# Kernel tuning notes

Measured on AMD Instinct MI355X. Metric: run time of the kernel, lower is better.

Reference implementation:

```python
"""Hybrid bidirectional encoder trunk: 2 layers with sandwich RMSNorm.

Layer 0 (even): one combined input projection D_MODEL -> 1536 columns split into
  mixer A (chunked gMLP spatial gating, 4 head groups x 128 ch, u/v halves) and
  mixer B (multi-scale centred mean pooling minus identity, 4 channel groups x 128 ch,
  windows 2/4/8/16), outputs concatenated (1024) -> one output projection.
Layer 1 (odd): mixer C, gated short convolution y = W_out(B * conv3(C * h)).
Every layer is followed by a dense SwiGLU FFN. Each sub-layer: x + RMSNorm_post(f(RMSNorm_pre(x))).

Inputs:  x_prompt (BATCH, SEQ, D_MODEL), x_sample (DEC_BATCH, DEC_SEQ, D_MODEL), weights.
Outputs: (y_prompt (BATCH, SEQ, D_MODEL), y_sample (DEC_BATCH, DEC_SEQ, D_MODEL)).
"""
import jax, jax.numpy as jnp
from jax import lax

D_MODEL = 1024
BATCH = 8
SEQ = 4096
DEPTH = 2
DEC_BATCH = 4
DEC_SEQ = 4096

CHUNK = 128
A_HEADS = 4
A_HEAD_DIM = 128
A_WIDTH = A_HEADS * A_HEAD_DIM
B_WINDOWS = (2, 4, 8, 16)
B_GROUPS = len(B_WINDOWS)
B_GROUP_DIM = 128
B_WIDTH = B_GROUPS * B_GROUP_DIM
AB_IN = 2 * A_WIDTH + B_WIDTH
AB_OUT = A_WIDTH + B_WIDTH
C_WIDTH = D_MODEL
CONV_W = 3
D_FF = -(-8 * D_MODEL // (3 * 256)) * 256
N_AB_LAYERS = (DEPTH + 1) // 2
N_C_LAYERS = DEPTH // 2
EPS = 1e-6


def rmsnorm(x, g):
    xf = x.astype(jnp.float32)
    y = xf * lax.rsqrt(jnp.mean(xf * xf, axis=-1, keepdims=True) + EPS)
    return (y * g.astype(jnp.float32)).astype(x.dtype)


def chunk_spatial_gate(u, v, g_v, w_s, b_s):
    bn, s, _ = v.shape
    n_c = s // CHUNK
    vf = v.reshape(bn, n_c, CHUNK, A_HEADS, A_HEAD_DIM).astype(jnp.float32)
    mu = jnp.mean(vf, axis=-1, keepdims=True)
    var = jnp.mean(jnp.square(vf - mu), axis=-1, keepdims=True)
    vn = ((vf - mu) * lax.rsqrt(var + EPS) * g_v.reshape(A_HEADS, A_HEAD_DIM).astype(jnp.float32)).astype(v.dtype)
    mixed = jnp.einsum('hpq,bcqhd->bcphd', w_s, vn) + jnp.transpose(b_s)[:, :, None]
    return u * mixed.reshape(bn, s, A_WIDTH)


def multiscale_pool(z, w_pool, pool_scale):
    s = z.shape[1]
    pos = jnp.arange(s)
    outs = []
    for gi, w in enumerate(B_WINDOWS):
        h = w // 2
        zg = z[..., gi * B_GROUP_DIM:(gi + 1) * B_GROUP_DIM].astype(jnp.float32)
        cs = jnp.cumsum(jnp.pad(zg, ((0, 0), (h + 1, h), (0, 0))), axis=1)
        win_sum = cs[:, w:w + s] - cs[:, 0:s]
        count = (jnp.minimum(pos + h, s) - jnp.maximum(pos - h, 0)).astype(jnp.float32)
        r = (win_sum / count[None, :, None] - zg).astype(z.dtype)
        outs.append(jnp.einsum('bsc,cd->bsd', r, w_pool[gi]))
    return jnp.concatenate(outs, axis=-1) * pool_scale


def mixer_ab(x, w_in, g_v, w_s, b_s, w_pool, pool_scale, w_out):
    hcomb = jnp.einsum('bsd,de->bse', x, w_in)
    u = jax.nn.gelu(hcomb[..., :A_WIDTH])
    v = jax.nn.gelu(hcomb[..., A_WIDTH:2 * A_WIDTH])
    z = hcomb[..., 2 * A_WIDTH:]
    a = chunk_spatial_gate(u, v, g_v, w_s, b_s)
    b = multiscale_pool(z, w_pool, pool_scale)
    return jnp.einsum('bse,ed->bsd', jnp.concatenate([a, b], axis=-1), w_out)


def mixer_c(x, w_in, conv_w, w_out):
    s = x.shape[1]
    hcomb = jnp.einsum('bsd,de->bse', x, w_in)
    gate_b = hcomb[..., :C_WIDTH]
    gate_c = hcomb[..., C_WIDTH:2 * C_WIDTH]
    hv = hcomb[..., 2 * C_WIDTH:]
    t = jnp.pad(gate_c * hv, ((0, 0), (1, 1), (0, 0)))
    conv = t[:, 0:s] * conv_w[0] + t[:, 1:s + 1] * conv_w[1] + t[:, 2:s + 2] * conv_w[2]
    return jnp.einsum('bse,ed->bsd', gate_b * conv, w_out)


def swiglu(x, w_gate, w_up, w_down):
    hg = jnp.einsum('bsd,df->bsf', x, w_gate)
    hu = jnp.einsum('bsd,df->bsf', x, w_up)
    return jnp.einsum('bsf,fd->bsd', jax.nn.silu(hg) * hu, w_down)


def trunk(x, norm_g, ab_w_in, ab_v_norm_g, ab_w_spatial, ab_b_spatial, ab_w_pool,
          ab_pool_scale, ab_w_out, c_w_in, c_conv_w, c_w_out, ffn_w_gate, ffn_w_up, ffn_w_down):
    for layer in range(DEPTH):
        g = norm_g[layer]
        h = rmsnorm(x, g[0])
        i = layer // 2
        if layer % 2 == 0:
            h = mixer_ab(h, ab_w_in[i], ab_v_norm_g[i], ab_w_spatial[i], ab_b_spatial[i],
                         ab_w_pool[i], ab_pool_scale[i], ab_w_out[i])
        else:
            h = mixer_c(h, c_w_in[i], c_conv_w[i], c_w_out[i])
        x = x + rmsnorm(h, g[1])
        h = swiglu(rmsnorm(x, g[2]), ffn_w_gate[layer], ffn_w_up[layer], ffn_w_down[layer])
        x = x + rmsnorm(h, g[3])
    return x


def setup_inputs(seed: int = 0) -> dict:
    key = jax.random.key(seed)
    ks = jax.random.split(key, 17)
    f32 = jnp.float32
    nrm = lambda k, shape, scale: jax.random.normal(k, shape, f32) * scale
    return {
        "x_prompt": jax.random.normal(ks[0], (BATCH, SEQ, D_MODEL), f32),
        "x_sample": jax.random.normal(ks[1], (DEC_BATCH, DEC_SEQ, D_MODEL), f32),
        "norm_g": 1.0 + nrm(ks[2], (DEPTH, 4, D_MODEL), 0.02),
        "ab_w_in": nrm(ks[3], (N_AB_LAYERS, D_MODEL, AB_IN), D_MODEL ** -0.5),
        "ab_v_norm_g": 1.0 + nrm(ks[4], (N_AB_LAYERS, A_WIDTH), 0.02),
        "ab_w_spatial": nrm(ks[5], (N_AB_LAYERS, A_HEADS, CHUNK, CHUNK), CHUNK ** -0.5),
        "ab_b_spatial": 1.0 + nrm(ks[6], (N_AB_LAYERS, A_HEADS, CHUNK), 0.02),
        "ab_w_pool": nrm(ks[7], (N_AB_LAYERS, B_GROUPS, B_GROUP_DIM, B_GROUP_DIM), B_GROUP_DIM ** -0.5),
        "ab_pool_scale": 1.0 + nrm(ks[8], (N_AB_LAYERS, B_WIDTH), 0.02),
        "ab_w_out": nrm(ks[9], (N_AB_LAYERS, AB_OUT, D_MODEL), AB_OUT ** -0.5),
        "c_w_in": nrm(ks[10], (N_C_LAYERS, D_MODEL, 3 * C_WIDTH), D_MODEL ** -0.5),
        "c_conv_w": nrm(ks[11], (N_C_LAYERS, CONV_W, C_WIDTH), CONV_W ** -0.5),
        "c_w_out": nrm(ks[12], (N_C_LAYERS, C_WIDTH, D_MODEL), C_WIDTH ** -0.5),
        "ffn_w_gate": nrm(ks[13], (DEPTH, D_MODEL, D_FF), D_MODEL ** -0.5),
        "ffn_w_up": nrm(ks[14], (DEPTH, D_MODEL, D_FF), D_MODEL ** -0.5),
        "ffn_w_down": nrm(ks[15], (DEPTH, D_FF, D_MODEL), D_FF ** -0.5),
    }


def reference(x_prompt, x_sample, norm_g, ab_w_in, ab_v_norm_g, ab_w_spatial, ab_b_spatial,
              ab_w_pool, ab_pool_scale, ab_w_out, c_w_in, c_conv_w, c_w_out,
              ffn_w_gate, ffn_w_up, ffn_w_down):
    y_prompt = trunk(x_prompt, norm_g, ab_w_in, ab_v_norm_g, ab_w_spatial, ab_b_spatial, ab_w_pool,
                     ab_pool_scale, ab_w_out, c_w_in, c_conv_w, c_w_out, ffn_w_gate, ffn_w_up, ffn_w_down)
    y_sample = trunk(x_sample, norm_g, ab_w_in, ab_v_norm_g, ab_w_spatial, ab_b_spatial, ab_w_pool,
                     ab_pool_scale, ab_w_out, c_w_in, c_conv_w, c_w_out, ffn_w_gate, ffn_w_up, ffn_w_down)
    return (y_prompt, y_sample)
```

## Files before the change

### kernel.hip

```cpp
#include <hip/hip_runtime.h>
#include <hip/hip_cooperative_groups.h>
#include <cstdio>
#include <cstdint>
namespace cg = cooperative_groups;

namespace pg8 {
#define PG8_LAS __attribute__((address_space(3)))
typedef unsigned short bf16_t;
typedef short bf16x8 __attribute__((ext_vector_type(8)));
typedef float f32x4 __attribute__((ext_vector_type(4)));
typedef unsigned u32x4 __attribute__((ext_vector_type(4)));
typedef unsigned u32x2 __attribute__((ext_vector_type(2)));
constexpr int BM = 256, BK = 64, HALF = 128, HTB = HALF * BK * 2  , STAGE_BYTES = 8 * HTB, NXCD = 8, WGM = 8;

__host__ __device__ __forceinline__ int lds_byte(int r, int c) { const int st = (r >> 4) * 2 + (c >> 5), rr = r & 15, cc = c & 31, ob = rr * 64 + cc * 2; return st * 1024 + (ob ^ (((ob >> 9) & 1) << 5)); }
__host__ __device__ __forceinline__ void stage_rc(int b, int& R, int& C) { const int st = b / 1024, sb = b % 1024, swz = sb ^ (((sb >> 9) & 1) << 5); R = (st >> 1) * 16 + swz / 64; C = (st & 1) * 32 + (swz % 64) / 2; }
__host__ __device__ __forceinline__ int perm32(int rho) { const int n = rho >> 4, i = rho & 15; return 8 * (i >> 2) + 4 * n + (i & 3); }

struct Unit { int pm, pn; };
struct Gemm { const bf16_t* A; const bf16_t* Bt; int M, N, K; };

struct StaticOrder {
    int nM, nN, nwg, G, c;
    __host__ __device__ void init(int M, int N, int G_, int c_) { nM = M / BM; nN = N / BM; nwg = nM * nN; G = G_; c = c_; }
    __host__ __device__ bool next(int i, Unit& u) const {
        const long L = (long)i * G + c; if (L >= nwg) return false;
        int wgid = (int)L; { const int q = nwg / NXCD, r = nwg % NXCD, xcd = wgid % NXCD, off = wgid / NXCD; wgid = (xcd < r ? xcd * (q + 1) : r * (q + 1) + (xcd - r) * q) + off; }
        const int nig = WGM * nN, gid = wgid / nig, fm = gid * WGM, gsz = (nM - fm) < WGM ? (nM - fm) : WGM;
        u.pm = fm + ((wgid % nig) % gsz); u.pn = (wgid % nig) / gsz; return true;
    }
    __device__ __forceinline__ void a_ready(const Unit&) const {}
    __device__ __forceinline__ void done(const Unit&) const {}
};

__device__ __forceinline__ unsigned cvt_pk_bf16(float lo, float hi) { unsigned r; asm volatile("v_cvt_pk_bf16_f32 %0, %1, %2" : "=v"(r) : "v"(lo), "v"(hi)); return r; }
__device__ __forceinline__ u32x4 pack8(const f32x4 v0, const f32x4 v1) { u32x4 w; w.x = cvt_pk_bf16(v0[0], v0[1]); w.y = cvt_pk_bf16(v0[2], v0[3]); w.z = cvt_pk_bf16(v1[0], v1[1]); w.w = cvt_pk_bf16(v1[2], v1[3]); return w; }
__device__ __forceinline__ float gelu_tanh(float x) { const float t = x * (1.0f + 0.044715f * x * x) * (-2.302208198f); return x * __builtin_amdgcn_rcpf(1.0f + __builtin_amdgcn_exp2f(t)); }
__device__ __forceinline__ float silu_f(float x) { return x * __builtin_amdgcn_rcpf(1.0f + __builtin_amdgcn_exp2f(x * (-1.4426950409f))); }
__device__ __forceinline__ f32x4 gelu4(const f32x4 v) { return (f32x4){gelu_tanh(v[0]), gelu_tanh(v[1]), gelu_tanh(v[2]), gelu_tanh(v[3])}; }
__device__ __forceinline__ f32x4 silu4(const f32x4 v) { return (f32x4){silu_f(v[0]), silu_f(v[1]), silu_f(v[2]), silu_f(v[3])}; }

struct EpiAct {
    static constexpr bool PERM = true, AFTER_DRAIN = false;
    bf16_t* O; int ldc; int n_act;
    __device__ __forceinline__ void operator()(const f32x4 (&acc)[2][2][4][2], const Unit& u, int wr, int wc, int fr, int fq) const {
        const int row0 = u.pm * BM + wr * 64 + fr, col0 = u.pn * BM + wc * 32 + 8 * fq; const bool act = u.pn < n_act;
#pragma unroll
        for (int ai = 0; ai < 2; ++ai)
#pragma unroll
            for (int m = 0; m < 4; ++m) { bf16_t* rowp = O + (size_t)(row0 + ai * HALF + m * 16) * ldc + col0;
#pragma unroll
                for (int bj = 0; bj < 2; ++bj) { f32x4 v0 = acc[ai][bj][m][0], v1 = acc[ai][bj][m][1];
                    if (act) { v0 = gelu4(v0); v1 = gelu4(v1); }
                    *(u32x4*)(rowp + bj * HALF) = pack8(v0, v1); } }
    }
};
struct EpiStats {
    static constexpr bool PERM = true, AFTER_DRAIN = false;
    bf16_t* O; float* part;
    __device__ __forceinline__ void operator()(const f32x4 (&acc)[2][2][4][2], const Unit& u, int wr, int wc, int fr, int fq) const {
        const int row0 = u.pm * BM + wr * 64 + fr, col0 = u.pn * BM + wc * 32 + 8 * fq;
#pragma unroll
        for (int ai = 0; ai < 2; ++ai)
#pragma unroll
            for (int m = 0; m < 4; ++m) { const int row = row0 + ai * HALF + m * 16; bf16_t* rowp = O + (size_t)row * 1024 + col0; float s = 0.f;
#pragma unroll
                for (int bj = 0; bj < 2; ++bj) { const f32x4 v0 = acc[ai][bj][m][0], v1 = acc[ai][bj][m][1];
                    s += (v0[0] * v0[0] + v0[1] * v0[1]) + (v0[2] * v0[2] + v0[3] * v0[3]) + (v1[0] * v1[0] + v1[1] * v1[1]) + (v1[2] * v1[2] + v1[3] * v1[3]);
                    *(u32x4*)(rowp + bj * HALF) = pack8(v0, v1); }
                s += __shfl_xor(s, 16); s += __shfl_xor(s, 32);
                if (fq == 0) part[(size_t)row * 16 + u.pn * 4 + wc] = s; }
    }
};
struct EpiSwiglu {
    static constexpr bool PERM = true, AFTER_DRAIN = false;
    bf16_t* O; int ldc;
    __device__ __forceinline__ void operator()(const f32x4 (&acc)[2][2][4][2], const Unit& u, int wr, int wc, int fr, int fq) const {
        const int row0 = u.pm * BM + wr * 64 + fr, col0 = u.pn * HALF + wc * 32 + 8 * fq;
#pragma unroll
        for (int ai = 0; ai < 2; ++ai)
#pragma unroll
            for (int m = 0; m < 4; ++m) { bf16_t* rowp = O + (size_t)(row0 + ai * HALF + m * 16) * ldc + col0;
                const f32x4 v0 = silu4(acc[ai][0][m][0]) * acc[ai][1][m][0], v1 = silu4(acc[ai][0][m][1]) * acc[ai][1][m][1];
                *(u32x4*)rowp = pack8(v0, v1); }
    }
};
struct EpiMulSplit {
    static constexpr bool PERM = true, AFTER_DRAIN = false;
    bf16_t* T; bf16_t* GB;
    __device__ __forceinline__ void operator()(const f32x4 (&acc)[2][2][4][2], const Unit& u, int wr, int wc, int fr, int fq) const {
        const int row0 = u.pm * BM + wr * 64 + fr;
        if (u.pn < 8) { const int col0 = u.pn * HALF + wc * 32 + 8 * fq;
#pragma unroll
            for (int ai = 0; ai < 2; ++ai)
#pragma unroll
                for (int m = 0; m < 4; ++m) { bf16_t* rowp = T + (size_t)(row0 + ai * HALF + m * 16) * 1024 + col0;
                    *(u32x4*)rowp = pack8(acc[ai][0][m][0] * acc[ai][1][m][0], acc[ai][0][m][1] * acc[ai][1][m][1]); }
        } else { const int col0 = (u.pn - 8) * BM + wc * 32 + 8 * fq;
#pragma unroll
            for (int ai = 0; ai < 2; ++ai)
#pragma unroll
                for (int m = 0; m < 4; ++m) { bf16_t* rowp = GB + (size_t)(row0 + ai * HALF + m * 16) * 1024 + col0;
#pragma unroll
                    for (int bj = 0; bj < 2; ++bj) *(u32x4*)(rowp + bj * HALF) = pack8(acc[ai][bj][m][0], acc[ai][bj][m][1]); }
        }
    }
};

template <class Epi, class Sched, bool ALIGN_EPI = false, bool SP2 = false>
__device__ __forceinline__ void gemm_phase(PG8_LAS unsigned char* lds, const Gemm g, const Sched& S, const Epi& E) {
    const int tid = threadIdx.x, wid = __builtin_amdgcn_readfirstlane(tid >> 6), lane = tid & 63, wr = wid >> 2, wc = wid & 3, fr = lane & 15, fq = lane >> 4;
    const int K = g.K, nt = K / BK;
    unsigned voffA[2], voffB[2];
#pragma unroll
    for (int i = 0; i < 2; ++i) { int R, C; stage_rc(tid * 16 + i * 8192, R, C); const int Rb = Epi::PERM ? ((R & ~31) + perm32(R & 31)) : R;
        voffA[i] = (unsigned)(R * K + C) * 2u; voffB[i] = (unsigned)(Rb * K + C) * 2u; }
    const size_t kstep = (size_t)(BK * 2);
    const size_t hstep = (size_t)HALF * K * 2;
    const size_t tstep = 2 * hstep;
    const unsigned ldsw = (unsigned)wid * 1024u;
    const int aoff = lds_byte(wr * 64 + fr, fq * 8), boff = lds_byte(wc * 32 + fr, fq * 8);
#define PG8_SA(b, h) (((b) * 2 + (h)) * HTB)
#define PG8_SB(b, h) ((4 + (b) * 2 + (h)) * HTB)
#define PG8_STAGE(bufoff, gbase, voff) do { _Pragma("unroll") for (int _i = 0; _i < 2; ++_i) \
        __builtin_amdgcn_global_load_lds((const unsigned*)((const char*)(gbase) + (voff)[_i]), (PG8_LAS unsigned*)(lds + (bufoff) + ldsw + _i * 8192), 16, 0, 0); } while (0)
#define PG8_LDA(dst, b, h) do { _Pragma("unroll") for (int m = 0; m < 4; ++m) _Pragma("unroll") for (int k = 0; k < 2; ++k) dst[m][k] = *(const PG8_LAS bf16x8*)(lds + PG8_SA(b, h) + aoff + m * 2048 + k * 1024); } while (0)
#define PG8_LDB(dst, b, h) do { _Pragma("unroll") for (int n = 0; n < 2; ++n) _Pragma("unroll") for (int k = 0; k < 2; ++k) dst[n][k] = *(const PG8_LAS bf16x8*)(lds + PG8_SB(b, h) + boff + n * 2048 + k * 1024); } while (0)
#define PG8_MMA(ai, bj, At, Bt) do { __builtin_amdgcn_s_setprio(1); _Pragma("unroll") for (int m = 0; m < 4; ++m) _Pragma("unroll") for (int n = 0; n < 2; ++n) _Pragma("unroll") for (int k = 0; k < 2; ++k) \
        acc[ai][bj][m][n] = __builtin_amdgcn_mfma_f32_16x16x32_bf16(Bt[n][k], At[m][k], acc[ai][bj][m][n], 0, 0, 0); __builtin_amdgcn_s_setprio(0); } while (0)
#define PG8_WAIT_V(n) asm volatile("s_waitcnt vmcnt(" #n ")" ::: "memory")
#define PG8_WAIT_L(n) asm volatile("s_waitcnt lgkmcnt(" #n ")" ::: "memory")
// ... 51 lines not shown
            PG8_BAR; PG8_WAIT_L(0); PG8_MMA(0, 1, At, B1); PG8_BAR;
            PG8_LDA(At, 0, 1); PG8_STAGE(PG8_SA(0, 0), a2, voffA);
            PG8_BAR; PG8_WAIT_L(0); PG8_MMA(1, 0, At, B0); PG8_BAR; PG8_SCHED;
            PG8_STAGE(PG8_SB(0, 1), b2 + hstep, voffB);
            PG8_WAIT_V(6); PG8_BAR; PG8_MMA(1, 1, At, B1); PG8_BAR;
            PG8_LDB(B0, 1, 0); PG8_SCHED; PG8_LDA(At, 1, 0); PG8_STAGE(PG8_SA(0, 1), a2 + hstep, voffA);
            PG8_WAIT_L(8); PG8_BAR; PG8_WAIT_L(0); PG8_MMA(0, 0, At, B0); PG8_BAR; PG8_SCHED;
            PG8_LDB(B1, 1, 1); PG8_STAGE(PG8_SB(1, 0), b3, voffB);
            PG8_BAR; PG8_WAIT_L(0); PG8_MMA(0, 1, At, B1); PG8_BAR;
            PG8_LDA(At, 1, 1); PG8_STAGE(PG8_SA(1, 0), a3, voffA);
            PG8_BAR; PG8_WAIT_L(0); PG8_MMA(1, 0, At, B0); PG8_BAR; PG8_SCHED;
            PG8_STAGE(PG8_SB(1, 1), b3 + hstep, voffB);
            PG8_WAIT_V(6); PG8_BAR; PG8_MMA(1, 1, At, B1); PG8_BAR;
            }
        }
        if constexpr (ALIGN_EPI) { if (wr == 0) PG8_BAR; }
        if constexpr (!Epi::AFTER_DRAIN) { E(acc, cur, wr, wc, fr, fq); S.done(cur); }
        if (!has_next) break;
#pragma unroll
        for (int a = 0; a < 2; ++a)
#pragma unroll
            for (int b = 0; b < 2; ++b)
#pragma unroll
                for (int m = 0; m < 4; ++m)
#pragma unroll
                    for (int n = 0; n < 2; ++n) acc[a][b][m][n] = (f32x4){0.f, 0.f, 0.f, 0.f};
        cur = nxt; cA = nA; cB = nB; ++ui;
        if constexpr (ALIGN_EPI) { if (wr == 1) PG8_BAR; }
    }
    PG8_WAIT_V(0);
    if constexpr (!ALIGN_EPI) { if (wr == 0) PG8_BAR; }
    PG8_BAR;
#undef PG8_SA
#undef PG8_SB
#undef PG8_STAGE
#undef PG8_LDA
#undef PG8_LDB
#undef PG8_MMA
#undef PG8_WAIT_V
#undef PG8_WAIT_L
#undef PG8_BAR
#undef PG8_SCHED
}
}

constexpr int D = 1024, SEQ = 4096, MP = 8 * SEQ, MS = 4 * SEQ, M = MP + MS;
constexpr int AB_IN = 1536, FF = 2816, CIN = 3072;
constexpr float EPS = 1e-6f;
constexpr int NWAVES = 8, NTHR = 512;

constexpr size_t MiB = 1u << 20;
constexpr size_t WS_WSB = 1 * MiB, WS_WPT = 1 * MiB + 128 * 1024;
constexpr size_t WS_W1 = 2 * MiB, WS_WO0 = 5 * MiB, WS_WGU0 = 7 * MiB, WS_WD0 = 18 * MiB, WS_WCI = 24 * MiB, WS_WCO = 30 * MiB, WS_WGU1 = 32 * MiB, WS_WD1 = 43 * MiB;
constexpr size_t WS_PART = 49 * MiB;
constexpr size_t WS_HF = 52 * MiB;
constexpr size_t WS_HC = WS_HF, WS_T = WS_HF, WS_GB = WS_HF + 96 * MiB;
constexpr size_t WS_HN = 316 * MiB;
constexpr size_t WS_MB = 412 * MiB;
constexpr size_t WS_END = 508 * MiB;
static_assert(WS_WD1 + (size_t)D * FF * 2 <= WS_PART && WS_PART + (size_t)M * 64 <= WS_HF && WS_HF + (size_t)M * FF * 2 <= WS_HN && WS_HN + (size_t)M * D * 2 <= WS_MB && WS_MB + (size_t)M * D * 2 <= WS_END, "d_ws map");
static_assert(WS_HC + (size_t)M * AB_IN * 2 <= WS_HN && WS_GB + (size_t)M * D * 2 <= WS_HN, "overlay map");

constexpr int LDS_BYTES = 147456;

#define LAS __attribute__((address_space(3)))
typedef unsigned short bf16;
typedef float f32x4 __attribute__((ext_vector_type(4)));
typedef unsigned u32x4 __attribute__((ext_vector_type(4)));
typedef unsigned u32x2 __attribute__((ext_vector_type(2)));
typedef short bf16x8 __attribute__((ext_vector_type(8)));
#define LDS_WAIT() asm volatile("s_waitcnt lgkmcnt(0)" ::: "memory")
__device__ __forceinline__ unsigned f2bf(float f) { unsigned u = __builtin_bit_cast(unsigned, f); return (u + 0x7fffu + ((u >> 16) & 1u)) >> 16; }
__device__ __forceinline__ unsigned pk2(float lo, float hi) { return f2bf(lo) | (f2bf(hi) << 16); }
__device__ __forceinline__ float bflo(unsigned u) { return __uint_as_float(u << 16); }
__device__ __forceinline__ float bfhi(unsigned u) { return __uint_as_float(u & 0xffff0000u); }
__device__ __forceinline__ float wave_sum(float v) {
#pragma unroll
    for (int o = 1; o < 64; o <<= 1) v += __shfl_xor(v, o);
    return v;
}


#define XB_TMO      128
#define XB_XCNT(j)  (256  + 64 * (j))
#define XB_XSUB(j)  (1280 + 64 * (j))
#define XB_XGEN(j)  (2304 + 64 * (j))
#define XB_TOP      3328
#define XB_TOPGEN   3392
#define XCD_BAR_WORDS 3456
#define XB_SPIN_CAP (1u << 18)
__device__ __forceinline__ unsigned xb_ld(unsigned* p)              { return __hip_atomic_load(p, __ATOMIC_RELAXED, __HIP_MEMORY_SCOPE_AGENT); }
__device__ __forceinline__ unsigned xb_add(unsigned* p, unsigned v) { return __hip_atomic_fetch_add(p, v, __ATOMIC_RELAXED, __HIP_MEMORY_SCOPE_AGENT); }
__device__ __forceinline__ unsigned xb_xcc_id() { return (unsigned)__builtin_amdgcn_s_getreg((3 << 11) | 20) & 0xFu; }
#define XB_SPIN(cond, bar) do { unsigned _sp = 0; while (cond) { __builtin_amdgcn_s_sleep(1); \
    if ((++_sp & 255u) == 0u) { if (xb_ld(&(bar)[XB_TMO])) break; if (_sp > XB_SPIN_CAP) { atomicAdd(&(bar)[XB_TMO], 1u); break; } } } } while (0)
struct XcdBarrier { unsigned* bar; unsigned x; volatile LAS unsigned* st; };
__device__ __forceinline__ XcdBarrier xcd_barrier_post(unsigned* bar, volatile LAS unsigned* st) {
    XcdBarrier b; b.bar = bar; b.x = xb_xcc_id(); b.st = st;
    if (threadIdx.x == 0) (void)xb_add(&bar[XB_XCNT(b.x)], 1u);
    return b;
}
__device__ __forceinline__ void xcd_barrier_complete(unsigned* bar, unsigned x, unsigned& nloc, unsigned& nx) {
    const unsigned G = gridDim.x * gridDim.y * gridDim.z;
    unsigned sum, cnt, mine, sp = 0u;
    for (;;) {
        sum = 0u; cnt = 0u; mine = 0u;
#pragma unroll
        for (unsigned j = 0; j < 16; ++j) { const unsigned c = xb_ld(&bar[XB_XCNT(j)]); sum += c; cnt += (c > 0u) ? 1u : 0u; mine = (j == x) ? c : mine; }
        if (sum == G) break;
        __builtin_amdgcn_s_sleep(1);
        if ((++sp & 255u) == 0u) { if (xb_ld(&bar[XB_TMO])) break; if (sp > XB_SPIN_CAP) { atomicAdd(&bar[XB_TMO], 1u); break; } }
    }
    nloc = mine > 0u ? mine : 1u; nx = cnt > 0u ? cnt : 1u;
// ... 5 lines not shown
        unsigned* bar = b.bar;
        __builtin_amdgcn_s_waitcnt(0);
        unsigned nloc = b.st[0], nx = b.st[1];
        if (nloc == 0u) { xcd_barrier_complete(bar, b.x, nloc, nx); b.st[0] = nloc; b.st[1] = nx; }
        const unsigned old = xb_add(&bar[XB_XSUB(b.x)], 1u);
        const unsigned gen = old / nloc;
        if (old + 1u == (gen + 1u) * nloc) {
            __builtin_amdgcn_fence(__ATOMIC_RELEASE, "agent");
            asm volatile("s_waitcnt vmcnt(0)" ::: "memory");
            const unsigned og = xb_add(&bar[XB_TOP], 1u);
            const unsigned tg = og / nx;
            if (og + 1u == (tg + 1u) * nx) xb_add(&bar[XB_TOPGEN], 1u);
            else XB_SPIN(xb_ld(&bar[XB_TOPGEN]) == tg, bar);
            __builtin_amdgcn_fence(__ATOMIC_ACQUIRE, "agent");
            xb_add(&bar[XB_XGEN(b.x)], 1u);
            asm volatile("s_waitcnt vmcnt(0)" ::: "memory");
        } else {
            XB_SPIN(xb_ld(&bar[XB_XGEN(b.x)]) == gen, bar);
            __builtin_amdgcn_fence(__ATOMIC_ACQUIRE, "agent");
            asm volatile("s_waitcnt vmcnt(0)" ::: "memory");
        }
    }
    __syncthreads();
}

struct Frame {
    LAS unsigned char* lds;
    int tid, lane, wave, G;
    const float* in[16]; float* out; unsigned char* ws;
};

__device__ __forceinline__ int map_row(int mode, int n0) {
    if (mode == 0) return n0;
    if (mode == 1) return 256 * (n0 >> 7) + (n0 & 127);
    if (mode == 2) return 256 * (n0 >> 7) + 128 + (n0 & 127);
    if (n0 < 1024) return 2048 + n0;
    if (n0 < 2048) { const int j = n0 - 1024; return 256 * (j >> 7) + (j & 127); }
    { const int j = n0 - 2048; return 256 * (j >> 7) + 128 + (j & 127); }
}
__device__ __forceinline__ void p0_transpose_item(const float* W, int K, int N, bf16* WT, int mode, LAS float* scr, int item, int lane) {
    const int nblk = N / 32, kb = item / nblk, nb = item % nblk, k0 = 64 * kb, n0 = 32 * nb; const int drow0 = map_row(mode, n0);
#pragma unroll 8
    for (int i = 0; i < 32; ++i) { const int kk = 2 * i + (lane >> 5); scr[kk * 33 + (lane & 31)] = W[(size_t)(k0 + kk) * N + n0 + (lane & 31)]; }
    LDS_WAIT(); asm volatile("" ::: "memory");
    const int c = lane & 7;
#pragma unroll
    for (int j = 0; j < 4; ++j) { const int n = (lane >> 3) + 8 * j; const LAS float* s = scr + (8 * c) * 33 + n;
        u32x4 o; o.x = pk2(s[0 * 33], s[1 * 33]); o.y = pk2(s[2 * 33], s[3 * 33]); o.z = pk2(s[4 * 33], s[5 * 33]); o.w = pk2(s[6 * 33], s[7 * 33]);
        *(u32x4*)(WT + (size_t)(drow0 + n) * K + k0 + 8 * c) = o; }
    LDS_WAIT(); asm volatile("" ::: "memory");
}

template <int MODE>
__device__ __forceinline__ void norm_phase(const Frame& F, const float* gpost, const float* gpre) {
    const int lane = F.lane, c0 = 8 * lane; const int gw = blockIdx.x * NWAVES + F.wave, NGW = F.G * NWAVES;
    const bf16* MBp = (const bf16*)(F.ws + WS_MB); const float* part = (const float*)(F.ws + WS_PART); bf16* HN = (bf16*)(F.ws + WS_HN);
    f32x4 gp[4], gn[4];
#pragma unroll
    for (int j = 0; j < 4; ++j) { const int c = c0 + (j >> 1) * 512 + (j & 1) * 4;
        gp[j] = (MODE != 0) ? *(const f32x4*)(gpost + c) : (f32x4){0.f, 0.f, 0.f, 0.f};
        gn[j] = (MODE != 3) ? *(const f32x4*)(gpre + c) : (f32x4){0.f, 0.f, 0.f, 0.f}; }
    for (int row = gw; row < M; row += NGW) {
        const float* xr = (MODE <= 1) ? (row < MP ? F.in[0] + (size_t)row * D : F.in[1] + (size_t)(row - MP) * D) : F.out + (size_t)row * D;
        f32x4 x[4];
#pragma unroll
        for (int j = 0; j < 4; ++j) x[j] = *(const f32x4*)(xr + c0 + (j >> 1) * 512 + (j & 1) * 4);
        if (MODE != 0) {
            const bf16* mr = MBp + (size_t)row * D;
            const u32x4 m0 = *(const u32x4*)(mr + c0), m1 = *(const u32x4*)(mr + 512 + c0);
            const float ps = lane < 16 ? part[(size_t)row * 16 + lane] : 0.f;
            const float rstd = 1.0f / sqrtf(wave_sum(ps) * (1.0f / D) + EPS);
            x[0] += (f32x4){bflo(m0.x), bfhi(m0.x), bflo(m0.y), bfhi(m0.y)} * rstd * gp[0];
            x[1] += (f32x4){bflo(m0.z), bfhi(m0.z), bflo(m0.w), bfhi(m0.w)} * rstd * gp[1];
            x[2] += (f32x4){bflo(m1.x), bfhi(m1.x), bflo(m1.y), bfhi(m1.y)} * rstd * gp[2];
            x[3] += (f32x4){bflo(m1.z), bfhi(m1.z), bflo(m1.w), bfhi(m1.w)} * rstd * gp[3];
            float* orow = F.out + (size_t)row * D;
#pragma unroll
            for (int j = 0; j < 4; ++j) *(f32x4*)(orow + c0 + (j >> 1) * 512 + (j & 1) * 4) = x[j];
        }
        if (MODE != 3) {
            float s2 = 0.f;
#pragma unroll
            for (int j = 0; j < 4; ++j) s2 += (x[j][0] * x[j][0] + x[j][1] * x[j][1]) + (x[j][2] * x[j][2] + x[j][3] * x[j][3]);
            const float r2 = 1.0f / sqrtf(wave_sum(s2) * (1.0f / D) + EPS);
            bf16* hr = HN + (size_t)row * D;
#pragma unroll
            for (int h = 0; h < 2; ++h) { const f32x4 a = x[2 * h] * r2 * gn[2 * h], b = x[2 * h + 1] * r2 * gn[2 * h + 1];
                u32x4 o; o.x = pk2(a[0], a[1]); o.y = pk2(a[2], a[3]); o.z = pk2(b[0], b[1]); o.w = pk2(b[2], b[3]);
                *(u32x4*)(hr + c0 + h * 512) = o; }
        }
    }
}

__device__ __forceinline__ void p0_prologue(const Frame& F) {
    LAS float* scr = (LAS float*)(F.lds + F.wave * 16384);
    const int gw = blockIdx.x * NWAVES + F.wave, NGW = F.G * NWAVES;
    constexpr int I_W1 = 16 * 48, I_SQ = 16 * 32, I_GU = 16 * 88, I_DN = 44 * 32, I_CI = 16 * 96;
    constexpr int NITEMS = I_W1 + I_SQ + 2 * (2 * I_GU + I_DN) + I_CI + I_SQ;
    for (int it = gw; it < NITEMS; it += NGW) {
        int r = it; const float* W; int K, N, mode; size_t off;
        if (r < I_W1) { W = F.in[3]; K = D; N = AB_IN; mode = 0; off = WS_W1; }
        else if ((r -= I_W1) < I_SQ) { W = F.in[9]; K = D; N = D; mode = 0; off = WS_WO0; }
        else if ((r -= I_SQ) < I_GU) { W = F.in[13]; K = D; N = FF; mode = 1; off = WS_WGU0; }
        else if ((r -= I_GU) < I_GU) { W = F.in[14]; K = D; N = FF; mode = 2; off = WS_WGU0; }
        else if ((r -= I_GU) < I_DN) { W = F.in[15]; K = FF; N = D; mode = 0; off = WS_WD0; }
        else if ((r -= I_DN) < I_CI) { W = F.in[10]; K = D; N = CIN; mode = 3; off = WS_WCI; }
        else if ((r -= I_CI) < I_SQ) { W = F.in[12]; K = D; N = D; mode = 0; off = WS_WCO; }
        else if ((r -= I_SQ) < I_GU) { W = F.in[13] + (size_t)D * FF; K = D; N = FF; mode = 1; off = WS_WGU1; }
        else if ((r -= I_GU) < I_GU) { W = F.in[14] + (size_t)D * FF; K = D; N = FF; mode = 2; off = WS_WGU1; }
        else { r -= I_GU; W = F.in[15] + (size_t)D * FF; K = FF; N = D; mode = 0; off = WS_WD1; }
        p0_transpose_item(W, K, N, (bf16*)(F.ws + off), mode, scr, r, F.lane);
    }
    bf16* WSB = (bf16*)(F.ws + WS_WSB); bf16* WPT = (bf16*)(F.ws + WS_WPT);
    for (int i = blockIdx.x * NTHR + F.tid; i < 65536; i += F.G * NTHR) {
        WSB[i] = (bf16)f2bf(F.in[5][i]);
        const int g = i >> 14, d = (i >> 7) & 127, c = i & 127;
        WPT[i] = (bf16)f2bf(F.in[7][(g * 128 + c) * 128 + d]);
    }
    norm_phase<0>(F, nullptr, F.in[2]);
}

constexpr int MXS = 272;
__device__ __forceinline__ void mm128(const LAS unsigned char* X, const LAS unsigned char* Y, int w, int fr, int fq, f32x4 (&acc)[8]) {
#pragma unroll
    for (int db = 0; db < 8; ++db) acc[db] = (f32x4){0.f, 0.f, 0.f, 0.f};
#pragma unroll
    for (int ks = 0; ks < 4; ++ks) {
        const bf16x8 yb = *(const LAS bf16x8*)(Y + (16 * w + fr) * MXS + ks * 64 + fq * 16);
#pragma unroll
        for (int db = 0; db < 8; ++db) { const bf16x8 xa = *(const LAS bf16x8*)(X + (db * 16 + fr) * MXS + ks * 64 + fq * 16);
            acc[db] = __builtin_amdgcn_mfma_f32_16x16x32_bf16(xa, yb, acc[db], 0, 0, 0); }
    }
}
__device__ __forceinline__ void mixer_phase(const Frame& F) {
    LAS unsigned char* X = F.lds; LAS unsigned char* Y = F.lds + 128 * MXS; LAS unsigned char* Z = F.lds + 256 * MXS;
    const int tid = F.tid, lane = F.lane, w = F.wave, fr = lane & 15, fq = lane >> 4;
    const bf16* HC = (const bf16*)(F.ws + WS_HC); bf16* AB = (bf16*)(F.ws + WS_HN);
    const bf16* WSB = (const bf16*)(F.ws + WS_WSB); const bf16* WPT = (const bf16*)(F.ws + WS_WPT);
    const float* gv = F.in[4]; const float* bs = F.in[6]; const float* psc = F.in[8];
    for (int idx = blockIdx.x; idx < (M / 128) * 8; idx += F.G) {
        const int chunk = idx >> 3, sub = idx & 7, r0 = chunk * 128;
        if (sub < 4) {
            const int h = sub;
#pragma unroll
            for (int i = 0; i < 4; ++i) { const int pc = tid + i * NTHR, row = pc >> 4, c16 = pc & 15;
                *(LAS u32x4*)(Y + row * MXS + c16 * 16) = *(const u32x4*)(WSB + (h * 128 + row) * 128 + c16 * 8); }
            { const int row = tid >> 2, seg = tid & 3; const bf16* vp = HC + (size_t)(r0 + row) * AB_IN + 512 + h * 128 + seg * 32;
              float v[32];
#pragma unroll
              for (int i = 0; i < 4; ++i) { const u32x4 rw = *(const u32x4*)(vp + 8 * i);
                  v[8 * i + 0] = bflo(rw.x); v[8 * i + 1] = bfhi(rw.x); v[8 * i + 2] = bflo(rw.y); v[8 * i + 3] = bfhi(rw.y);
                  v[8 * i + 4] = bflo(rw.z); v[8 * i + 5] = bfhi(rw.z); v[8 * i + 6] = bflo(rw.w); v[8 * i + 7] = bfhi(rw.w); }
              float s = 0.f;
#pragma unroll
              for (int e = 0; e < 32; ++e) s += v[e];
              s += __shfl_xor(s, 1); s += __shfl_xor(s, 2); const float mu = s * (1.0f / 128.0f);
              float q = 0.f;
#pragma unroll
              for (int e = 0; e < 32; ++e) { v[e] -= mu; q += v[e] * v[e]; }
              q += __shfl_xor(q, 1); q += __shfl_xor(q, 2); const float rstd = 1.0f / sqrtf(q * (1.0f / 128.0f) + EPS);
              const float* gvp = gv + h * 128 + seg * 32;
#pragma unroll
              for (int e4 = 0; e4 < 8; ++e4) { const f32x4 g4 = *(const f32x4*)(gvp + 4 * e4);
#pragma unroll
                  for (int e = 0; e < 4; ++e) { const int d = seg * 32 + 4 * e4 + e;
                      *(LAS unsigned short*)(X + d * MXS + row * 2) = (unsigned short)f2bf(v[4 * e4 + e] * rstd * g4[e]); } }
            }
            __syncthreads();
            f32x4 acc[8]; mm128(X, Y, w, fr, fq, acc);
            const int p = 16 * w + fr; const float bias = bs[h * 128 + p];
            const bf16* up = HC + (size_t)(r0 + p) * AB_IN + h * 128 + fq * 4; bf16* op = AB + (size_t)(r0 + p) * D + h * 128 + fq * 4;
#pragma unroll
            for (int db = 0; db < 8; ++db) { const u32x2 uu = *(const u32x2*)(up + db * 16);
                u32x2 o; o.x = pk2(bflo(uu.x) * (acc[db][0] + bias), bfhi(uu.x) * (acc[db][1] + bias)); o.y = pk2(bflo(uu.y) * (acc[db][2] + bias), bfhi(uu.y) * (acc[db][3] + bias));
                *(u32x2*)(op + db * 16) = o; }
            __syncthreads();
        } else {
            const int gi = sub - 4, hh = 1 << gi; const int pos0 = r0 & (SEQ - 1);
#pragma unroll
            for (int i = 0; i < 4; ++i) { const int pc = tid + i * NTHR, row = pc >> 4, c16 = pc & 15;
                *(LAS u32x4*)(X + row * MXS + c16 * 16) = *(const u32x4*)(WPT + (gi * 128 + row) * 128 + c16 * 8); }
            for (int pc = tid; pc < 144 * 16; pc += NTHR) { const int zr = pc >> 4, c16 = pc & 15, pos = pos0 + zr - 8;
                u32x4 val = (u32x4){0u, 0u, 0u, 0u};
                if (pos >= 0 && pos < SEQ) val = *(const u32x4*)(HC + (size_t)(r0 + zr - 8) * AB_IN + 1024 + gi * 128 + c16 * 8);
                *(LAS u32x4*)(Z + zr * MXS + c16 * 16) = val; }
            __syncthreads();
            { const int i = tid >> 2, seg = tid & 3, pos = pos0 + i;
              const int hi = (pos + hh < SEQ) ? pos + hh : SEQ, lo = (pos - hh > 0) ? pos - hh : 0; const float inv = 1.0f / (float)(hi - lo);
#pragma unroll
              for (int gq = 0; gq < 4; ++gq) { const int cb = (seg * 32 + gq * 8) * 2;
                  float s[8];
#pragma unroll
                  for (int e = 0; e < 8; ++e) s[e] = 0.f;
                  for (int j = -hh; j < hh; ++j) { const u32x4 rw = *(const LAS u32x4*)(Z + (i + 8 + j) * MXS + cb);
                      s[0] += bflo(rw.x); s[1] += bfhi(rw.x); s[2] += bflo(rw.y); s[3] += bfhi(rw.y); s[4] += bflo(rw.z); s[5] += bfhi(rw.z); s[6] += bflo(rw.w); s[7] += bfhi(rw.w); }
                  const u32x4 zc = *(const LAS u32x4*)(Z + (i + 8) * MXS + cb);
                  u32x4 o; o.x = pk2(s[0] * inv - bflo(zc.x), s[1] * inv - bfhi(zc.x)); o.y = pk2(s[2] * inv - bflo(zc.y), s[3] * inv - bfhi(zc.y));
                  o.z = pk2(s[4] * inv - bflo(zc.z), s[5] * inv - bfhi(zc.z)); o.w = pk2(s[6] * inv - bflo(zc.w), s[7] * inv - bfhi(zc.w));
                  *(LAS u32x4*)(Y + i * MXS + cb) = o; }
            }
            __syncthreads();
            f32x4 acc[8]; mm128(X, Y, w, fr, fq, acc);
            const int i = 16 * w + fr; const float* pp = psc + gi * 128 + fq * 4; bf16* op = AB + (size_t)(r0 + i) * D + 512 + gi * 128 + fq * 4;
#pragma unroll
            for (int db = 0; db < 8; ++db) { const f32x4 sc = *(const f32x4*)(pp + db * 16); const f32x4 r = acc[db] * sc;
                u32x2 o; o.x = pk2(r[0], r[1]); o.y = pk2(r[2], r[3]); *(u32x2*)(op + db * 16) = o; }
            __syncthreads();
        }
    }
}

__device__ __forceinline__ void conv_phase(const Frame& F) {
    const bf16* T = (const bf16*)(F.ws + WS_T); const bf16* GB = (const bf16*)(F.ws + WS_GB); bf16* CV = (bf16*)(F.ws + WS_HN);
    const float* cw = F.in[11];
    for (int item = blockIdx.x * NTHR + F.tid; item < M * 128; item += F.G * NTHR) {
        const int row = item >> 7, c8 = (item & 127) * 8, pos = row & (SEQ - 1);
        const size_t o = (size_t)row * D + c8;
        const u32x4 z4 = (u32x4){0u, 0u, 0u, 0u};
        const u32x4 t1 = *(const u32x4*)(T + o), t0 = pos > 0 ? *(const u32x4*)(T + o - D) : z4, t2 = pos < SEQ - 1 ? *(const u32x4*)(T + o + D) : z4, gb = *(const u32x4*)(GB + o);
        const f32x4 w0a = *(const f32x4*)(cw + c8), w0b = *(const f32x4*)(cw + c8 + 4), w1a = *(const f32x4*)(cw + D + c8), w1b = *(const f32x4*)(cw + D + c8 + 4),
                    w2a = *(const f32x4*)(cw + 2 * D + c8), w2b = *(const f32x4*)(cw + 2 * D + c8 + 4);
        const f32x4 a0 = (f32x4){bflo(t0.x), bfhi(t0.x), bflo(t0.y), bfhi(t0.y)}, b0 = (f32x4){bflo(t0.z), bfhi(t0.z), bflo(t0.w), bfhi(t0.w)};
        const f32x4 a1 = (f32x4){bflo(t1.x), bfhi(t1.x), bflo(t1.y), bfhi(t1.y)}, b1 = (f32x4){bflo(t1.z), bfhi(t1.z), bflo(t1.w), bfhi(t1.w)};
        const f32x4 a2 = (f32x4){bflo(t2.x), bfhi(t2.x), bflo(t2.y), bfhi(t2.y)}, b2 = (f32x4){bflo(t2.z), bfhi(t2.z), bflo(t2.w), bfhi(t2.w)};
        const f32x4 ga = (f32x4){bflo(gb.x), bfhi(gb.x), bflo(gb.y), bfhi(gb.y)}, gbb = (f32x4){bflo(gb.z), bfhi(gb.z), bflo(gb.w), bfhi(gb.w)};
        const f32x4 ra = ga * (a0 * w0a + a1 * w1a + a2 * w2a), rb = gbb * (b0 * w0b + b1 * w1b + b2 * w2b);
        u32x4 ov; ov.x = pk2(ra[0], ra[1]); ov.y = pk2(ra[2], ra[3]); ov.z = pk2(rb[0], rb[1]); ov.w = pk2(rb[2], rb[3]);
        *(u32x4*)(CV + o) = ov;
    }
}

struct Args { const float* in[16]; float* out; unsigned char* ws; };
__global__ void __launch_bounds__(NTHR, 2) mk_fwd(Args args) {
    extern __shared__ __attribute__((aligned(16))) unsigned char lds_raw[];
    cg::grid_group grid = cg::this_grid();
    Frame F;
    F.lds = (LAS unsigned char*)lds_raw;
    F.tid = threadIdx.x; F.lane = F.tid & 63; F.wave = __builtin_amdgcn_readfirstlane(F.tid >> 6); F.G = gridDim.x;
#pragma unroll
    for (int i = 0; i < 16; ++i) F.in[i] = args.in[i];
    F.out = args.out; F.ws = args.ws;
    unsigned char* ws = args.ws;
    bf16* HN = (bf16*)(ws + WS_HN); bf16* MB = (bf16*)(ws + WS_MB); bf16* HF = (bf16*)(ws + WS_HF); float* PART = (float*)(ws + WS_PART);
    const float* ng = F.in[2];
    const int bid = (int)blockIdx.x;

    volatile LAS unsigned* bst = (volatile LAS unsigned*)(F.lds + LDS_BYTES - 64);
    if (F.tid < 16) bst[F.tid] = 0u;
    unsigned* barw = (unsigned*)ws;
    if (bid == 0) for (int i = F.tid; i < XCD_BAR_WORDS; i += NTHR) __hip_atomic_store(barw + i, 0u, __ATOMIC_RELAXED, __HIP_MEMORY_SCOPE_AGENT);
    p0_prologue(F);
    grid.sync();
    const XcdBarrier xbar = xcd_barrier_post(barw, bst);
#define GRID_BAR() xcd_barrier(xbar)
    { pg8::Gemm g{HN, (const bf16*)(ws + WS_W1), M, AB_IN, D}; pg8::StaticOrder S; S.init(M, AB_IN, F.G, bid);
      pg8::EpiAct E{(bf16*)(ws + WS_HC), AB_IN, 4};
      pg8::gemm_phase<pg8::EpiAct, pg8::StaticOrder, true, true>(F.lds, g, S, E); }
    GRID_BAR();
    mixer_phase(F);
    GRID_BAR();
    { pg8::Gemm g{HN, (const bf16*)(ws + WS_WO0), M, D, D}; pg8::StaticOrder S; S.init(M, D, F.G, bid);
      pg8::EpiStats E{MB, PART};
      pg8::gemm_phase<pg8::EpiStats, pg8::StaticOrder, true, true>(F.lds, g, S, E); }
    GRID_BAR();
    norm_phase<1>(F, ng + 1 * D, ng + 2 * D);
    GRID_BAR();
    { pg8::Gemm g{HN, (const bf16*)(ws + WS_WGU0), M, 2 * FF, D}; pg8::StaticOrder S; S.init(M, 2 * FF, F.G, bid);
      pg8::EpiSwiglu E{HF, FF};
      pg8::gemm_phase<pg8::EpiSwiglu, pg8::StaticOrder, true, true>(F.lds, g, S, E); }
    GRID_BAR();
    { pg8::Gemm g{HF, (const bf16*)(ws + WS_WD0), M, D, FF}; pg8::StaticOrder S; S.init(M, D, F.G, bid);
      pg8::EpiStats E{MB, PART};
      pg8::gemm_phase<pg8::EpiStats, pg8::StaticOrder, true, true>(F.lds, g, S, E); }
    GRID_BAR();
    norm_phase<2>(F, ng + 3 * D, ng + 4 * D);
    GRID_BAR();
    { pg8::Gemm g{HN, (const bf16*)(ws + WS_WCI), M, CIN, D}; pg8::StaticOrder S; S.init(M, CIN, F.G, bid);
      pg8::EpiMulSplit E{(bf16*)(ws + WS_T), (bf16*)(ws + WS_GB)};
      pg8::gemm_phase<pg8::EpiMulSplit, pg8::StaticOrder, true, true>(F.lds, g, S, E); }
    GRID_BAR();
    conv_phase(F);
    GRID_BAR();
    { pg8::Gemm g{HN, (const bf16*)(ws + WS_WCO), M, D, D}; pg8::StaticOrder S; S.init(M, D, F.G, bid);
      pg8::EpiStats E{MB, PART};
      pg8::gemm_phase<pg8::EpiStats, pg8::StaticOrder, true, true>(F.lds, g, S, E); }
    GRID_BAR();
    norm_phase<2>(F, ng + 5 * D, ng + 6 * D);
    GRID_BAR();
    { pg8::Gemm g{HN, (const bf16*)(ws + WS_WGU1), M, 2 * FF, D}; pg8::StaticOrder S; S.init(M, 2 * FF, F.G, bid);
      pg8::EpiSwiglu E{HF, FF};
      pg8::gemm_phase<pg8::EpiSwiglu, pg8::StaticOrder, true, true>(F.lds, g, S, E); }
    GRID_BAR();
    { pg8::Gemm g{HF, (const bf16*)(ws + WS_WD1), M, D, FF}; pg8::StaticOrder S; S.init(M, D, F.G, bid);
      pg8::EpiStats E{MB, PART};
      pg8::gemm_phase<pg8::EpiStats, pg8::StaticOrder, true, true>(F.lds, g, S, E); }
    GRID_BAR();
    norm_phase<3>(F, ng + 7 * D, nullptr);
}

extern "C" void kernel_launch(void* const* d_in, const int* in_sizes, int n_in, void* d_out, int out_size, void* d_ws, size_t ws_size, hipStream_t stream) {
    static int grid = 0;
    if (grid == 0) {
        if (n_in != 16 || out_size != M * D || ws_size < WS_END) { fprintf(stderr, "kernel_launch: unexpected shapes (n_in %d, out %d, ws %zu); nothing launched\n", n_in, out_size, ws_size); grid = -1; return; }
        int dev = 0, cus = 0, per_cu = 0;
        if (hipGetDevice(&dev) != hipSuccess || hipDeviceGetAttribute(&cus, hipDeviceAttributeMultiprocessorCount, dev) != hipSuccess) { grid = -1; return; }
        if (hipFuncSetAttribute((const void*)mk_fwd, hipFuncAttributeMaxDynamicSharedMemorySize, LDS_BYTES) != hipSuccess) { fprintf(stderr, "kernel_launch: hipFuncSetAttribute failed\n"); grid = -1; return; }
        if (hipOccupancyMaxActiveBlocksPerMultiprocessor(&per_cu, (const void*)mk_fwd, NTHR, LDS_BYTES) != hipSuccess || per_cu < 1) { fprintf(stderr, "kernel_launch: occupancy query says %d\n", per_cu); per_cu = 1; }
        (void)hipGetLastError();
        grid = cus;
    }
    if (grid < 0) return;
    Args a{};
    for (int i = 0; i < 16; ++i) a.in[i] = (const float*)d_in[i];
    a.out = (float*)d_out; a.ws = (unsigned char*)d_ws;
    void* kargs[] = {&a};
    hipError_t e = hipLaunchCooperativeKernel((const void*)mk_fwd, dim3(grid), dim3(NTHR), kargs, LDS_BYTES, stream);
    if (e != hipSuccess) fprintf(stderr, "kernel_launch: cooperative launch failed: %s (grid %d)\n", hipGetErrorString(e), grid);
}
```

Baseline: 2.670 ms.

## Rebuild residual stream from bf16 normalized activations instead of an fp32 buffer

Norm phases after the first stop reading and writing an fp32 residual stream in the output buffer. Each phase now stores the per-row RMS in a new workspace slot. The next phase rebuilds the residual from the bf16 pre-normalized activations (HN) times that RMS, divided by the previous gain. The conv output moves to the GB region so HN survives for that rebuild, and an ifdef-guarded probe GEMM is added. This cuts large fp32 residual traffic per norm phase. The risks are bf16 rounding of the residual stream and division by the gain, which breaks if a gain element is near zero.

Measured after the change: 2.508 ms. 6.1% less time.

```diff
diff --git a/kernel.hip b/kernel.hip
--- a/kernel.hip
+++ b/kernel.hip
@@ -74,9 +74,10 @@
 };
 struct EpiSwiglu {
     static constexpr bool PERM = true, AFTER_DRAIN = false;
-    bf16_t* O; int ldc;
+    bf16_t* O; int ldc; bool dry;
     __device__ __forceinline__ void operator()(const f32x4 (&acc)[2][2][4][2], const Unit& u, int wr, int wc, int fr, int fq) const {
         const int row0 = u.pm * BM + wr * 64 + fr, col0 = u.pn * HALF + wc * 32 + 8 * fq;
+        if (dry) { if (acc[0][0][0][0][0] == 1.2345e-30f) O[0] = 0; return; }
 #pragma unroll
         for (int ai = 0; ai < 2; ++ai)
 #pragma unroll
@@ -234,13 +235,14 @@
 constexpr size_t MiB = 1u << 20;
 constexpr size_t WS_WSB = 1 * MiB, WS_WPT = 1 * MiB + 128 * 1024;
 constexpr size_t WS_W1 = 2 * MiB, WS_WO0 = 5 * MiB, WS_WGU0 = 7 * MiB, WS_WD0 = 18 * MiB, WS_WCI = 24 * MiB, WS_WCO = 30 * MiB, WS_WGU1 = 32 * MiB, WS_WD1 = 43 * MiB;
+constexpr size_t WS_RINV = 48 * MiB + 512 * 1024;
 constexpr size_t WS_PART = 49 * MiB;
 constexpr size_t WS_HF = 52 * MiB;
 constexpr size_t WS_HC = WS_HF, WS_T = WS_HF, WS_GB = WS_HF + 96 * MiB;
 constexpr size_t WS_HN = 316 * MiB;
 constexpr size_t WS_MB = 412 * MiB;
 constexpr size_t WS_END = 508 * MiB;
-static_assert(WS_WD1 + (size_t)D * FF * 2 <= WS_PART && WS_PART + (size_t)M * 64 <= WS_HF && WS_HF + (size_t)M * FF * 2 <= WS_HN && WS_HN + (size_t)M * D * 2 <= WS_MB && WS_MB + (size_t)M * D * 2 <= WS_END, "d_ws map");
+static_assert(WS_WD1 + (size_t)D * FF * 2 <= WS_RINV && WS_RINV + (size_t)M * 4 <= WS_PART && WS_PART + (size_t)M * 64 <= WS_HF && WS_HF + (size_t)M * FF * 2 <= WS_HN && WS_HN + (size_t)M * D * 2 <= WS_MB && WS_MB + (size_t)M * D * 2 <= WS_END, "d_ws map");
 static_assert(WS_HC + (size_t)M * AB_IN * 2 <= WS_HN && WS_GB + (size_t)M * D * 2 <= WS_HN, "overlay map");
 
 constexpr int LDS_BYTES = 147456;
@@ -352,19 +354,29 @@
 }
 
 template <int MODE>
-__device__ __forceinline__ void norm_phase(const Frame& F, const float* gpost, const float* gpre) {
+__device__ __forceinline__ void norm_phase(const Frame& F, const float* gold, const float* gpost, const float* gpre) {
     const int lane = F.lane, c0 = 8 * lane; const int gw = blockIdx.x * NWAVES + F.wave, NGW = F.G * NWAVES;
-    const bf16* MBp = (const bf16*)(F.ws + WS_MB); const float* part = (const float*)(F.ws + WS_PART); bf16* HN = (bf16*)(F.ws + WS_HN);
-    f32x4 gp[4], gn[4];
+    const bf16* MBp = (const bf16*)(F.ws + WS_MB); const float* part = (const float*)(F.ws + WS_PART); bf16* HN = (bf16*)(F.ws + WS_HN); float* RINV = (float*)(F.ws + WS_RINV);
+    f32x4 gp[4], gn[4], go[4];
 #pragma unroll
     for (int j = 0; j < 4; ++j) { const int c = c0 + (j >> 1) * 512 + (j & 1) * 4;
         gp[j] = (MODE != 0) ? *(const f32x4*)(gpost + c) : (f32x4){0.f, 0.f, 0.f, 0.f};
-        gn[j] = (MODE != 3) ? *(const f32x4*)(gpre + c) : (f32x4){0.f, 0.f, 0.f, 0.f}; }
+        gn[j] = (MODE != 3) ? *(const f32x4*)(gpre + c) : (f32x4){0.f, 0.f, 0.f, 0.f};
+        if (MODE >= 2) { const f32x4 t = *(const f32x4*)(gold + c); go[j] = (f32x4){1.0f / t[0], 1.0f / t[1], 1.0f / t[2], 1.0f / t[3]}; } else go[j] = (f32x4){0.f, 0.f, 0.f, 0.f}; }
     for (int row = gw; row < M; row += NGW) {
-        const float* xr = (MODE <= 1) ? (row < MP ? F.in[0] + (size_t)row * D : F.in[1] + (size_t)(row - MP) * D) : F.out + (size_t)row * D;
         f32x4 x[4];
-#pragma unroll
-        for (int j = 0; j < 4; ++j) x[j] = *(const f32x4*)(xr + c0 + (j >> 1) * 512 + (j & 1) * 4);
+        if (MODE <= 1) {
+            const float* xr = row < MP ? F.in[0] + (size_t)row * D : F.in[1] + (size_t)(row - MP) * D;
+#pragma unroll
+            for (int j = 0; j < 4; ++j) x[j] = *(const f32x4*)(xr + c0 + (j >> 1) * 512 + (j & 1) * 4);
+        } else {
+            const bf16* hr = HN + (size_t)row * D; const float ri = RINV[row];
+            const u32x4 h0 = *(const u32x4*)(hr + c0), h1 = *(const u32x4*)(hr + 512 + c0);
+            x[0] = (f32x4){bflo(h0.x), bfhi(h0.x), bflo(h0.y), bfhi(h0.y)} * ri * go[0];
+            x[1] = (f32x4){bflo(h0.z), bfhi(h0.z), bflo(h0.w), bfhi(h0.w)} * ri * go[1];
+            x[2] = (f32x4){bflo(h1.x), bfhi(h1.x), bflo(h1.y), bfhi(h1.y)} * ri * go[2];
+            x[3] = (f32x4){bflo(h1.z), bfhi(h1.z), bflo(h1.w), bfhi(h1.w)} * ri * go[3];
+        }
         if (MODE != 0) {
             const bf16* mr = MBp + (size_t)row * D;
             const u32x4 m0 = *(const u32x4*)(mr + c0), m1 = *(const u32x4*)(mr + 512 + c0);
@@ -374,15 +386,17 @@
             x[1] += (f32x4){bflo(m0.z), bfhi(m0.z), bflo(m0.w), bfhi(m0.w)} * rstd * gp[1];
             x[2] += (f32x4){bflo(m1.x), bfhi(m1.x), bflo(m1.y), bfhi(m1.y)} * rstd * gp[2];
             x[3] += (f32x4){bflo(m1.z), bfhi(m1.z), bflo(m1.w), bfhi(m1.w)} * rstd * gp[3];
+        }
+        if (MODE == 3) {
             float* orow = F.out + (size_t)row * D;
 #pragma unroll
             for (int j = 0; j < 4; ++j) *(f32x4*)(orow + c0 + (j >> 1) * 512 + (j & 1) * 4) = x[j];
-        }
-        if (MODE != 3) {
+        } else {
             float s2 = 0.f;
 #pragma unroll
             for (int j = 0; j < 4; ++j) s2 += (x[j][0] * x[j][0] + x[j][1] * x[j][1]) + (x[j][2] * x[j][2] + x[j][3] * x[j][3]);
-            const float r2 = 1.0f / sqrtf(wave_sum(s2) * (1.0f / D) + EPS);
+            const float rinv = sqrtf(wave_sum(s2) * (1.0f / D) + EPS), r2 = 1.0f / rinv;
+            if (MODE != 0 && lane == 0) RINV[row] = rinv;
             bf16* hr = HN + (size_t)row * D;
 #pragma unroll
             for (int h = 0; h < 2; ++h) { const f32x4 a = x[2 * h] * r2 * gn[2 * h], b = x[2 * h + 1] * r2 * gn[2 * h + 1];
@@ -417,7 +431,7 @@
         const int g = i >> 14, d = (i >> 7) & 127, c = i & 127;
         WPT[i] = (bf16)f2bf(F.in[7][(g * 128 + c) * 128 + d]);
     }
-    norm_phase<0>(F, nullptr, F.in[2]);
+    norm_phase<0>(F, nullptr, nullptr, F.in[2]);
 }
 
 constexpr int MXS = 272;
@@ -511,7 +525,7 @@
 }
 
 __device__ __forceinline__ void conv_phase(const Frame& F) {
-    const bf16* T = (const bf16*)(F.ws + WS_T); const bf16* GB = (const bf16*)(F.ws + WS_GB); bf16* CV = (bf16*)(F.ws + WS_HN);
+    const bf16* T = (const bf16*)(F.ws + WS_T); const bf16* GB = (const bf16*)(F.ws + WS_GB); bf16* CV = (bf16*)(F.ws + WS_GB);
     const float* cw = F.in[11];
     for (int item = blockIdx.x * NTHR + F.tid; item < M * 128; item += F.G * NTHR) {
         const int row = item >> 7, c8 = (item & 127) * 8, pos = row & (SEQ - 1);
@@ -563,17 +577,23 @@
       pg8::EpiStats E{MB, PART};
       pg8::gemm_phase<pg8::EpiStats, pg8::StaticOrder, true, true>(F.lds, g, S, E); }
     GRID_BAR();
-    norm_phase<1>(F, ng + 1 * D, ng + 2 * D);
+    norm_phase<1>(F, nullptr, ng + 1 * D, ng + 2 * D);
     GRID_BAR();
     { pg8::Gemm g{HN, (const bf16*)(ws + WS_WGU0), M, 2 * FF, D}; pg8::StaticOrder S; S.init(M, 2 * FF, F.G, bid);
-      pg8::EpiSwiglu E{HF, FF};
+      pg8::EpiSwiglu E{HF, FF, false};
       pg8::gemm_phase<pg8::EpiSwiglu, pg8::StaticOrder, true, true>(F.lds, g, S, E); }
     GRID_BAR();
+#ifdef PROBE_P5
+    { pg8::Gemm g{HN, (const bf16*)(ws + WS_WGU0), M, 2 * FF, D}; pg8::StaticOrder S; S.init(M, 2 * FF, F.G, bid);
+      pg8::EpiSwiglu E{HF, FF, (PROBE_P5 == 2) && (args.out != nullptr)};
+      pg8::gemm_phase<pg8::EpiSwiglu, pg8::StaticOrder, true, true>(F.lds, g, S, E); }
+    GRID_BAR();
+#endif
     { pg8::Gemm g{HF, (const bf16*)(ws + WS_WD0), M, D, FF}; pg8::StaticOrder S; S.init(M, D, F.G, bid);
       pg8::EpiStats E{MB, PART};
       pg8::gemm_phase<pg8::EpiStats, pg8::StaticOrder, true, true>(F.lds, g, S, E); }
     GRID_BAR();
-    norm_phase<2>(F, ng + 3 * D, ng + 4 * D);
+    norm_phase<2>(F, ng + 2 * D, ng + 3 * D, ng + 4 * D);
     GRID_BAR();
     { pg8::Gemm g{HN, (const bf16*)(ws + WS_WCI), M, CIN, D}; pg8::StaticOrder S; S.init(M, CIN, F.G, bid);
       pg8::EpiMulSplit E{(bf16*)(ws + WS_T), (bf16*)(ws + WS_GB)};
@@ -581,21 +601,21 @@
     GRID_BAR();
     conv_phase(F);
     GRID_BAR();
-    { pg8::Gemm g{HN, (const bf16*)(ws + WS_WCO), M, D, D}; pg8::StaticOrder S; S.init(M, D, F.G, bid);
+    { pg8::Gemm g{(const bf16*)(ws + WS_GB), (const bf16*)(ws + WS_WCO), M, D, D}; pg8::StaticOrder S; S.init(M, D, F.G, bid);
       pg8::EpiStats E{MB, PART};
       pg8::gemm_phase<pg8::EpiStats, pg8::StaticOrder, true, true>(F.lds, g, S, E); }
     GRID_BAR();
-    norm_phase<2>(F, ng + 5 * D, ng + 6 * D);
+    norm_phase<2>(F, ng + 4 * D, ng + 5 * D, ng + 6 * D);
     GRID_BAR();
     { pg8::Gemm g{HN, (const bf16*)(ws + WS_WGU1), M, 2 * FF, D}; pg8::StaticOrder S; S.init(M, 2 * FF, F.G, bid);
-      pg8::EpiSwiglu E{HF, FF};
+      pg8::EpiSwiglu E{HF, FF, false};
       pg8::gemm_phase<pg8::EpiSwiglu, pg8::StaticOrder, true, true>(F.lds, g, S, E); }
     GRID_BAR();
     { pg8::Gemm g{HF, (const bf16*)(ws + WS_WD1), M, D, FF}; pg8::StaticOrder S; S.init(M, D, F.G, bid);
       pg8::EpiStats E{MB, PART};
       pg8::gemm_phase<pg8::EpiStats, pg8::StaticOrder, true, true>(F.lds, g, S, E); }
     GRID_BAR();
-    norm_phase<3>(F, ng + 7 * D, nullptr);
+    norm_phase<3>(F, ng + 6 * D, ng + 7 * D, nullptr);
 }
 
 extern "C" void kernel_launch(void* const* d_in, const int* in_sizes, int n_in, void* d_out, int out_size, void* d_ws, size_t ws_size, hipStream_t stream) {
```
